# Optimization experiments

Measured on AMD Instinct MI355X. Metric: run time of the kernel, lower is better.

Reference implementation:

```python
"""Hybrid bidirectional encoder trunk (DEPTH layers) applied with the same weights to two request groups.

Each layer:
  h = RMSNorm_pre(x)
  one combined input projection of h -> columns for
     mixer A: global GQA with per-head RMS-normalised q/k and 2-D axial rotary over the token grid
     mixer B: windowed GQA (|t-s| <= 128) with a learned per-head sink logit, 1-D rotary
     mixer C: Hawk/Griffin recurrent branch: centred width-4 depthwise conv -> bidirectional RG-LRU,
              multiplied by a GeLU gate branch
     per-channel merge gates (one D_MODEL-wide sigmoid gate per branch)
  each branch -> its own D_MODEL-wide projection, gated sum, one output projection
  x = x + RMSNorm_post(mixer_out)
  x = x + RMSNorm_post2(SquaredReLU-MLP(RMSNorm_pre2(x)))

Inputs : x_prompt (BATCH, SEQ, D_MODEL), x_sample (DEC_BATCH, DEC_SEQ, D_MODEL), per-layer weights stacked on a
         leading DEPTH axis.
Outputs: (y_prompt (BATCH, SEQ, D_MODEL), y_sample (DEC_BATCH, DEC_SEQ, D_MODEL)).
"""
import jax, jax.numpy as jnp
from jax import lax

D_MODEL = 2048
BATCH = 4
SEQ = 8192
DEPTH = 4
DEC_BATCH = 2
DEC_SEQ = 8192

HEAD_DIM = 128
A_HEADS = 8
A_KV = 2
B_HEADS = 8
B_KV = 2
C_WIDTH = 1024
C_BLOCKS = 8
C_BLOCK_W = C_WIDTH // C_BLOCKS
CONV_W = 4
LRU_C = 8.0
MIX_W = 1024
N_BRANCH = 3
FF = 4 * D_MODEL
WINDOW = 128
Q_BLOCK = 128
GRID_W = 64
ROPE_THETA = 10000.0
EPS = 1e-6

SPLIT_SIZES = (A_HEADS * HEAD_DIM, A_KV * HEAD_DIM, A_KV * HEAD_DIM,
               B_HEADS * HEAD_DIM, B_KV * HEAD_DIM, B_KV * HEAD_DIM,
               C_WIDTH, C_WIDTH, N_BRANCH * D_MODEL)
IN_W = 1024 + 256 + 256 + 1024 + 256 + 256 + 1024 + 1024 + 3 * 2048


def _rms_norm(x, g):
    xf = x.astype(jnp.float32)
    y = xf * lax.rsqrt(jnp.mean(jnp.square(xf), axis=-1, keepdims=True) + EPS)
    return (y * g.astype(jnp.float32)).astype(x.dtype)


def _rope_angles_1d(s):
    t = jnp.arange(s, dtype=jnp.float32)
    inv = ROPE_THETA ** (-jnp.arange(0, HEAD_DIM, 2, dtype=jnp.float32) / HEAD_DIM)
    return t[:, None] * inv[None, :]


def _rope_angles_axial(s):
    rows = s // GRID_W
    row = jnp.repeat(jnp.arange(rows, dtype=jnp.float32), GRID_W)
    col = jnp.tile(jnp.arange(GRID_W, dtype=jnp.float32), rows)
    half = HEAD_DIM // 2
    inv = ROPE_THETA ** (-jnp.arange(0, half, 2, dtype=jnp.float32) / half)
    return jnp.concatenate([row[:, None] * inv[None, :], col[:, None] * inv[None, :]], axis=-1)


def _apply_rope(x, ang):
    cos = jnp.cos(ang)[None, :, None, :]
    sin = jnp.sin(ang)[None, :, None, :]
    x1, x2 = jnp.split(x.astype(jnp.float32), 2, axis=-1)
    return jnp.concatenate([x1 * cos - x2 * sin, x2 * cos + x1 * sin], axis=-1).astype(x.dtype)


def _global_attention(q, k, v):
    b, s, h, d = q.shape
    kvh = k.shape[2]
    g = h // kvh
    nb = s // Q_BLOCK
    scale = d ** -0.5
    qb = q.reshape(b, nb, Q_BLOCK, kvh, g, d).transpose(1, 0, 2, 3, 4, 5)

    def block(qi):
        sc = jnp.einsum('bqhgd,bkhd->bhgqk', qi, k, preferred_element_type=jnp.float32) * scale
        p = jax.nn.softmax(sc, axis=-1)
        return jnp.einsum('bhgqk,bkhd->bqhgd', p.astype(v.dtype), v)

    o = lax.map(block, qb)
    return o.transpose(1, 0, 2, 3, 4, 5).reshape(b, s, h * d)


def _window_attention(q, k, v, sink):
    b, s, h, d = q.shape
    kvh = k.shape[2]
    g = h // kvh
    nb = s // Q_BLOCK
    scale = d ** -0.5
    pad = ((0, 0), (Q_BLOCK, Q_BLOCK), (0, 0), (0, 0))
    kp = jnp.pad(k, pad)
    vp = jnp.pad(v, pad)

    def bands(t):
        return jnp.concatenate(
            [t[:, o * Q_BLOCK: o * Q_BLOCK + s].reshape(b, nb, Q_BLOCK, kvh, d) for o in range(3)], axis=2)

    kb = bands(kp)
    vb = bands(vp)
    qb = q.reshape(b, nb, Q_BLOCK, kvh, g, d)
    sc = jnp.einsum('bnqhgd,bnkhd->bnhgqk', qb, kb, preferred_element_type=jnp.float32) * scale
    blk = jnp.arange(nb)[:, None, None] * Q_BLOCK
    qpos = blk + jnp.arange(Q_BLOCK)[None, :, None]
    kpos = blk - Q_BLOCK + jnp.arange(3 * Q_BLOCK)[None, None, :]
    valid = (jnp.abs(qpos - kpos) <= WINDOW) & (kpos >= 0) & (kpos < s)
    sc = jnp.where(valid[None, :, None, None], sc, -jnp.inf)
    sk = sink.astype(jnp.float32).reshape(kvh, g)[None, None, :, :, None, None]
    m = jnp.maximum(jnp.max(sc, axis=-1, keepdims=True), sk)
    e = jnp.exp(sc - m)
    p = e / (jnp.sum(e, axis=-1, keepdims=True) + jnp.exp(sk - m))
    o = jnp.einsum('bnhgqk,bnkhd->bnqhgd', p.astype(v.dtype), vb)
    return o.reshape(b, s, h * d)


def _lru_combine(c1, c2):
    a1, b1 = c1
    a2, b2 = c2
    return a1 * a2, a2 * b1 + b2


def _rglru_branch(xc, yc, conv_w, conv_b, gate_r_w, gate_r_b, gate_i_w, gate_i_b, lru_lambda):
    b, s, c = xc.shape
    left = CONV_W // 2
    xp = jnp.pad(xc, ((0, 0), (left, CONV_W - 1 - left), (0, 0)))
    u = conv_b
    for j in range(CONV_W):
        u = u + xp[:, j:j + s] * conv_w[j]
    ub = u.reshape(b, s, C_BLOCKS, C_BLOCK_W)
    uf = u.astype(jnp.float32)

    def direction(dd, reverse):
        r = jax.nn.sigmoid((jnp.einsum('bsnc,nce->bsne', ub, gate_r_w[dd]).reshape(b, s, c)
                            + gate_r_b[dd]).astype(jnp.float32))
        i = jax.nn.sigmoid((jnp.einsum('bsnc,nce->bsne', ub, gate_i_w[dd]).reshape(b, s, c)
                            + gate_i_b[dd]).astype(jnp.float32))
        log_a = LRU_C * r * jax.nn.log_sigmoid(lru_lambda[dd].astype(jnp.float32))
        a = jnp.exp(log_a)
        drive = jnp.sqrt(-jnp.expm1(2.0 * log_a)) * (i * uf)
        _, hs = lax.associative_scan(_lru_combine, (a, drive), axis=1, reverse=reverse)
        return hs

    hsum = direction(0, False) + direction(1, True)
    return (hsum * jax.nn.gelu(yc.astype(jnp.float32), approximate=True)).astype(xc.dtype)


def _mixer(h, p):
    b, s, _ = h.shape
    proj = h @ p['w_in']
    parts = []
    off = 0
    for sz in SPLIT_SIZES:
        parts.append(proj[..., off:off + sz])
        off += sz
    qa, ka, va, qb, kb, vb, xc, yc, gates = parts

    ang_ax = _rope_angles_axial(s)
    qa = _apply_rope(_rms_norm(qa.reshape(b, s, A_HEADS, HEAD_DIM), p['q_norm_a']), ang_ax)
    ka = _apply_rope(_rms_norm(ka.reshape(b, s, A_KV, HEAD_DIM), p['k_norm_a']), ang_ax)
    oa = _global_attention(qa, ka, va.reshape(b, s, A_KV, HEAD_DIM))

    ang_1d = _rope_angles_1d(s)
    qb = _apply_rope(qb.reshape(b, s, B_HEADS, HEAD_DIM), ang_1d)
    kb = _apply_rope(kb.reshape(b, s, B_KV, HEAD_DIM), ang_1d)
    ob = _window_attention(qb, kb, vb.reshape(b, s, B_KV, HEAD_DIM), p['sink_b'])

    oc = _rglru_branch(xc, yc, p['conv_w'], p['conv_b'], p['gate_r_w'], p['gate_r_b'],
                       p['gate_i_w'], p['gate_i_b'], p['lru_lambda'])

    g = jax.nn.sigmoid(gates.astype(jnp.float32)).astype(h.dtype).reshape(b, s, N_BRANCH, D_MODEL)
    wb = p['w_branch']
    merged = (g[:, :, 0] * (oa @ wb[0]) + g[:, :, 1] * (ob @ wb[1]) + g[:, :, 2] * (oc @ wb[2]))
    return merged @ p['w_out']


def _mlp(h, w_in, w_out):
    return jnp.square(jax.nn.relu(h @ w_in)) @ w_out


def _trunk(x, layers):
    for p in layers:
        x = x + _rms_norm(_mixer(_rms_norm(x, p['norm_mix_pre']), p), p['norm_mix_post'])
        x = x + _rms_norm(_mlp(_rms_norm(x, p['norm_ffn_pre']), p['w_ffn_in'], p['w_ffn_out']),
                          p['norm_ffn_post'])
    return x


def setup_inputs(seed: int = 0) -> dict:
    key = jax.random.key(seed)
    ks = jax.random.split(key, 24)
    f32 = jnp.float32
    nrm = lambda k, shape, scale: jax.random.normal(k, shape, f32) * scale
    gain = lambda k, shape: 1.0 + 0.05 * jax.random.normal(k, shape, f32)
    a_c = jax.random.uniform(ks[14], (DEPTH, 2, C_WIDTH), f32, 0.9, 0.999)
    a0 = a_c ** (1.0 / LRU_C)
    lru_lambda = jnp.log(a0) - jnp.log1p(-a0)
    return {
        'x_prompt': jax.random.normal(ks[0], (BATCH, SEQ, D_MODEL), f32),
        'x_sample': jax.random.normal(ks[1], (DEC_BATCH, DEC_SEQ, D_MODEL), f32),
        'norm_mix_pre': gain(ks[2], (DEPTH, D_MODEL)),
        'norm_mix_post': gain(ks[3], (DEPTH, D_MODEL)),
        'norm_ffn_pre': gain(ks[4], (DEPTH, D_MODEL)),
        'norm_ffn_post': gain(ks[5], (DEPTH, D_MODEL)),
        'w_in': nrm(ks[6], (DEPTH, D_MODEL, IN_W), D_MODEL ** -0.5),
        'q_norm_a': gain(ks[7], (DEPTH, HEAD_DIM)),
        'k_norm_a': gain(ks[8], (DEPTH, HEAD_DIM)),
        'sink_b': nrm(ks[9], (DEPTH, B_HEADS), 0.5),
        'conv_w': nrm(ks[10], (DEPTH, CONV_W, C_WIDTH), CONV_W ** -0.5),
        'conv_b': nrm(ks[11], (DEPTH, C_WIDTH), 0.01),
        'gate_r_w': nrm(ks[12], (DEPTH, 2, C_BLOCKS, C_BLOCK_W, C_BLOCK_W), C_BLOCK_W ** -0.5),
        'gate_r_b': nrm(ks[13], (DEPTH, 2, C_WIDTH), 0.01),
        'gate_i_w': nrm(ks[15], (DEPTH, 2, C_BLOCKS, C_BLOCK_W, C_BLOCK_W), C_BLOCK_W ** -0.5),
        'gate_i_b': nrm(ks[16], (DEPTH, 2, C_WIDTH), 0.01),
        'lru_lambda': lru_lambda,
        'w_branch': nrm(ks[17], (DEPTH, N_BRANCH, MIX_W, D_MODEL), MIX_W ** -0.5),
        'w_out': nrm(ks[18], (DEPTH, D_MODEL, D_MODEL), D_MODEL ** -0.5),
        'w_ffn_in': nrm(ks[19], (DEPTH, D_MODEL, FF), D_MODEL ** -0.5),
        'w_ffn_out': nrm(ks[20], (DEPTH, FF, D_MODEL), FF ** -0.5),
    }


def reference(x_prompt, x_sample, norm_mix_pre, norm_mix_post, norm_ffn_pre, norm_ffn_post, w_in,
              q_norm_a, k_norm_a, sink_b, conv_w, conv_b, gate_r_w, gate_r_b, gate_i_w, gate_i_b,
              lru_lambda, w_branch, w_out, w_ffn_in, w_ffn_out):
    layers = [dict(norm_mix_pre=norm_mix_pre[l], norm_mix_post=norm_mix_post[l],
                   norm_ffn_pre=norm_ffn_pre[l], norm_ffn_post=norm_ffn_post[l],
                   w_in=w_in[l], q_norm_a=q_norm_a[l], k_norm_a=k_norm_a[l], sink_b=sink_b[l],
                   conv_w=conv_w[l], conv_b=conv_b[l], gate_r_w=gate_r_w[l], gate_r_b=gate_r_b[l],
                   gate_i_w=gate_i_w[l], gate_i_b=gate_i_b[l], lru_lambda=lru_lambda[l],
                   w_branch=w_branch[l], w_out=w_out[l], w_ffn_in=w_ffn_in[l], w_ffn_out=w_ffn_out[l])
              for l in range(DEPTH)]
    y_prompt = _trunk(x_prompt, layers)
    y_sample = _trunk(x_sample, layers)
    return (y_prompt, y_sample)
```

## Files before the change

kernel.hip:

```cpp
#include <hip/hip_runtime.h>
#include <cstdio>
#include <cstdint>

#ifndef PH_MASK
#define PH_MASK 0xFFF
#endif
#ifndef SUBMASK
#define SUBMASK 7
#endif
#ifndef SD_A
#define SD_A 2
#endif
#ifndef SD_B
#define SD_B 1
#endif
#ifndef MK_SINGLE
#define MK_SINGLE 1
#endif

#define LAS __attribute__((address_space(3)))
#define GAS __attribute__((address_space(1)))
#define CAS __attribute__((address_space(4)))
typedef unsigned short bf16;
typedef short bf16x8 __attribute__((ext_vector_type(8)));
typedef short s16x4 __attribute__((ext_vector_type(4)));
typedef float f32x4 __attribute__((ext_vector_type(4)));
typedef float f32x2 __attribute__((ext_vector_type(2)));
typedef float f32x16 __attribute__((ext_vector_type(16)));
typedef unsigned u32x4 __attribute__((ext_vector_type(4)));
typedef unsigned u32x2 __attribute__((ext_vector_type(2)));

constexpr int DM = 2048, SEQ = 8192, NTOK = 49152, TC = 16384, NCHUNK = 3, DEPTH = 4;
constexpr int INW = 11264, PWD = 5120, GWD = 6144, FFD = 8192, MWD = 1024, HD = 128;
constexpr int QA_OFF = 0, KA_OFF = 1024, VA_OFF = 1280, QB_OFF = 1536, KB_OFF = 2560, VB_OFF = 2816, XC_OFF = 3072, YC_OFF = 4096;
constexpr int NPROMPT_TOK = 32768;
constexpr float EPS = 1e-6f;
constexpr int LC = 32, NTCH = SEQ / LC;

constexpr size_t MiB = 1u << 20;
constexpr size_t WS_CTL = 0, CTL_ZERO_BYTES = 1 * MiB;
constexpr size_t WS_WIN = 2 * MiB;
constexpr size_t WS_WBR = 46 * MiB;
constexpr size_t WS_WOUT = 58 * MiB;
constexpr size_t WS_W1 = 66 * MiB;
constexpr size_t WS_W2 = 98 * MiB;
constexpr size_t WS_WG = 130 * MiB;
constexpr size_t WS_SUM = 131 * MiB;
constexpr size_t WS_CAR = 139 * MiB;
constexpr size_t WS_BRS = 143 * MiB;
constexpr size_t WS_H = 207 * MiB;
constexpr size_t WS_P = 271 * MiB;
constexpr size_t WS_G = 431 * MiB;
constexpr size_t WS_O = 623 * MiB;
constexpr size_t WS_END = 719 * MiB;
constexpr int CW_BAR = 4096;

constexpr int LDS_BYTES = 147456;
constexpr int MISC_OFF = 143360;

__device__ __forceinline__ unsigned cvt_pk_bf16(float lo, float hi) { unsigned r; asm volatile("v_cvt_pk_bf16_f32 %0, %1, %2" : "=v"(r) : "v"(lo), "v"(hi)); return r; }
__device__ __forceinline__ float bf_lo(unsigned w) { return __uint_as_float(w << 16); }
__device__ __forceinline__ float bf_hi(unsigned w) { return __uint_as_float(w & 0xffff0000u); }
__device__ __forceinline__ float bf2f(bf16 b) { return __uint_as_float(((unsigned)b) << 16); }
__device__ __forceinline__ float fast_sigmoid(float v) { return __builtin_amdgcn_rcpf(1.0f + __builtin_amdgcn_exp2f(-1.4426950408889634f * v)); }
__device__ __forceinline__ float wave_sum(float v, int lane) {
#pragma unroll
    for (int o = 1; o < 64; o <<= 1) v += __int_as_float(__builtin_amdgcn_ds_bpermute((lane ^ o) << 2, __float_as_int(v)));
    return v;
}

__device__ const double ROPE_F1[64] = {
1.59154943091895346e-01, 1.37822502603982849e-01, 1.19349370211248862e-01, 1.03352296618434064e-01, 8.94994016088910133e-02, 7.75032887553740585e-02, 6.71150830052272551e-02, 5.81192674418762462e-02,
5.03292121044697269e-02, 4.35833029420947638e-02, 3.77415888468699103e-02, 3.26828760272190911e-02, 2.83022152813622411e-02, 2.45087241866802648e-02, 2.12237020815031856e-02, 1.83789966569160986e-02,
1.59154943091895339e-02, 1.37822502603982842e-02, 1.19349370211248869e-02, 1.03352296618434060e-02, 8.94994016088910202e-03, 7.75032887553740654e-03, 6.71150830052272551e-03, 5.81192674418762427e-03,
5.03292121044697286e-03, 4.35833029420947656e-03, 3.77415888468699086e-03, 3.26828760272190893e-03, 2.83022152813622403e-03, 2.45087241866802661e-03, 2.12237020815031847e-03, 1.83789966569160995e-03,
1.59154943091895335e-03, 1.37822502603982846e-03, 1.19349370211248865e-03, 1.03352296618434069e-03, 8.94994016088910115e-04, 7.75032887553740654e-04, 6.71150830052272508e-04, 5.81192674418762427e-04,
5.03292121044697243e-04, 4.35833029420947678e-04, 3.77415888468699086e-04, 3.26828760272190871e-04, 2.83022152813622381e-04, 2.45087241866802661e-04, 2.12237020815031847e-04, 1.83789966569160984e-04,
// ... 271 lines not shown
}
__device__ __forceinline__ int v_st(int k, int c) { const int kk = (k & ~0xC) | ((k & 4) << 1) | ((k & 8) >> 1); return ((kk >> 3) * 4 + (c >> 5)) * 512 + ((kk & 7) * 32 + (c & 31)) * 2; }
__device__ __forceinline__ int v_rd_base(int lane) { return ((lane & 3) << 3) | (((lane >> 2) & 3) << 6) | (((lane >> 4) & 1) << 5) | (((lane >> 5) & 1) << 8); }
constexpr int v_rd_off(int d0, int ks, int half) { return d0 * 512 + ks * 4096 + half * 2048; }
template <int OFF> __device__ __forceinline__ s16x4 tr_read(int vb) {
  s16x4 r; asm volatile("ds_read_b64_tr_b16 %0, %1 offset:%2" : "=&v"(r) : "v"(vb), "i"(OFF) : "memory"); return r;
}
template <int D0> __device__ __forceinline__ void pv_one(f32x16& od, int vb, bf16x8 pa0, bf16x8 pa1, bf16x8 pa2, bf16x8 pa3) {
  const s16x4 l0 = tr_read<v_rd_off(D0, 0, 0)>(vb), h0 = tr_read<v_rd_off(D0, 0, 1)>(vb), l1 = tr_read<v_rd_off(D0, 1, 0)>(vb), h1 = tr_read<v_rd_off(D0, 1, 1)>(vb);
  const s16x4 l2 = tr_read<v_rd_off(D0, 2, 0)>(vb), h2 = tr_read<v_rd_off(D0, 2, 1)>(vb), l3 = tr_read<v_rd_off(D0, 3, 0)>(vb), h3 = tr_read<v_rd_off(D0, 3, 1)>(vb);
  asm volatile("s_waitcnt lgkmcnt(0)" ::: "memory"); SBAR();
#define PK(L, H) (bf16x8){L[0], L[1], L[2], L[3], H[0], H[1], H[2], H[3]}
  od = __builtin_amdgcn_mfma_f32_32x32x16_bf16(pa0, PK(l0, h0), od, 0, 0, 0);
  od = __builtin_amdgcn_mfma_f32_32x32x16_bf16(pa1, PK(l1, h1), od, 0, 0, 0);
  od = __builtin_amdgcn_mfma_f32_32x32x16_bf16(pa2, PK(l2, h2), od, 0, 0, 0);
  od = __builtin_amdgcn_mfma_f32_32x32x16_bf16(pa3, PK(l3, h3), od, 0, 0, 0);
#undef PK
}
__device__ __forceinline__ void pv_d0(f32x16* o, int vb, bf16x8 pa0, bf16x8 pa1, bf16x8 pa2, bf16x8 pa3) {
  pv_one<0>(o[0], vb, pa0, pa1, pa2, pa3); pv_one<1>(o[1], vb, pa0, pa1, pa2, pa3); pv_one<2>(o[2], vb, pa0, pa1, pa2, pa3); pv_one<3>(o[3], vb, pa0, pa1, pa2, pa3);
}

template <int MODE, int SD>
__device__ __forceinline__ void attn_unit(const bf16* __restrict__ Qb, const bf16* __restrict__ Kh, const bf16* __restrict__ Vh, bf16* __restrict__ Ob, int NT, int dq0, float sink, char* lds) {
  int tid_ = threadIdx.x; asm volatile("" : "+v"(tid_));
  const int tid = tid_, wid = tid >> 6, lane = tid & 63, r32 = lane & 31, hi = lane >> 5;
  bf16* V_lds = (bf16*)lds; bf16* K_lds = (bf16*)(lds + 2 * SHM_V);
  float* ws = (float*)(lds + 2 * SHM_V + 2 * SHM_K) + wid * 64; float* li_l = ws; float* al_l = ws + 32;
  float m_reg = MODE ? sink * (1.0f / SCALE) : -1e30f, l_reg = MODE ? 1.0f : 0.0f; f32x16 o[4] = {}; bf16x8 qr[8];
  const bf16* Qw = Qb + (long)(wid * QBLK + r32) * LDQ + hi * 8;
#pragma unroll
  for (int d0 = 0; d0 < 8; ++d0) qr[d0] = *reinterpret_cast<const bf16x8*>(Qw + d0 * 16);
  const int sr = tid >> 4, sc = (tid & 15) * 8, vst0 = v_st(sr, sc), vst1 = v_st(32 + sr, sc);
  const int vb0 = (int)(uintptr_t)V_lds + v_rd_base(lane);
  const int mb0 = dq0 + wid * QBLK + r32 + 128 - 4 * hi;
  struct { bf16x8 vs0, vs1, ks0, ks1; } sr_[SD];
#define SLOAD(i, k0) do { sr_[i].vs0 = *reinterpret_cast<const bf16x8*>(&Vh[(long)((k0) + sr) * LDK + sc]); sr_[i].vs1 = *reinterpret_cast<const bf16x8*>(&Vh[(long)((k0) + 32 + sr) * LDK + sc]); \
    sr_[i].ks0 = *reinterpret_cast<const bf16x8*>(&Kh[(long)((k0) + sr) * LDK + sc]); sr_[i].ks1 = *reinterpret_cast<const bf16x8*>(&Kh[(long)((k0) + 32 + sr) * LDK + sc]); } while (0)
#define SWRITE(b, i) do { *(bf16x8*)((char*)V_lds + (b) * SHM_V + vst0) = sr_[i].vs0;          \
    *(bf16x8*)((char*)V_lds + (b) * SHM_V + vst1) = sr_[i].vs1; int kc = sc * 2;               \
    *(bf16x8*)((char*)K_lds + (b) * SHM_K + KSWZ(sr, kc)) = sr_[i].ks0;                       \
    *(bf16x8*)((char*)K_lds + (b) * SHM_K + KSWZ(32 + sr, kc)) = sr_[i].ks1; } while (0)
#define SWAIT() do { if constexpr (SD == 2) asm volatile("s_waitcnt vmcnt(4)" ::: "memory"); else asm volatile("s_waitcnt vmcnt(0)" ::: "memory"); } while (0)
#define RESC(a) do { if (__any((a) < 1.f)) { if (hi == 0) al_l[r32] = (a); asm volatile("s_waitcnt lgkmcnt(0)" ::: "memory"); \
    _Pragma("unroll") for (int d = 0; d < 4; ++d) _Pragma("unroll") for (int r = 0; r < 16; ++r) o[d][r] *= al_l[crow(r, hi)]; } } while (0)
#define PSM(P0, P1, MN, AL, J) partialSM<MODE != 0>(P0, P1, m_reg, MN, AL, mb0 - 64 * (J))
  f32x16 pA0, pA1, pB0, pB1; float mnA, mnB, alA, alB; bf16x8 pa0, pa1, pa2, pa3;
  constexpr int SE = 0, SO = SD - 1;
  SLOAD(SE, 0); asm volatile("s_waitcnt vmcnt(0)" ::: "memory"); SWRITE(0, SE); __syncthreads();
  qkt(pA0, pA1, K_lds, qr, r32, hi); PSM(pA0, pA1, mnA, alA, 0);
  SLOAD(SO, KVBLK); if constexpr (SD == 2) { if (2 < NT) SLOAD(SE, 2 * KVBLK); }
  SWAIT(); SWRITE(1, SO); __syncthreads();
  for (int j = 1; j + 1 < NT; j += 2) {
    SBAR(); qkt(pB0, pB1, (bf16*)((char*)K_lds + SHM_K), qr, r32, hi);
    finishSM(pA0, pA1, alA, l_reg, pa0, pa1, pa2, pa3); SBAR();
// ... 145 lines not shown
    u32x2* o8 = (u32x2*)orow + lane;
#pragma unroll
    for (int j = 0; j < 8; ++j) { const f32x4 gg = gr[64 * j]; u32x2 w; w.x = cvt_pk_bf16(v[j].x * rstd * gg.x, v[j].y * rstd * gg.y); w.y = cvt_pk_bf16(v[j].z * rstd * gg.z, v[j].w * rstd * gg.w); o8[64 * j] = w; }
}
template <bool SECOND>
__device__ __forceinline__ void resid_norm_row(const float* yrow, const float* xold, float* xout, const float* g1, const float* g2, bf16* hrow, int lane) {
    const f32x4* yr = (const f32x4*)yrow + lane; const f32x4* xr = (const f32x4*)xold + lane; const f32x4* g1r = (const f32x4*)g1 + lane;
    f32x4 v[8]; float s = 0.f;
#pragma unroll
    for (int j = 0; j < 8; ++j) { v[j] = yr[64 * j]; s += (v[j].x * v[j].x + v[j].y * v[j].y) + (v[j].z * v[j].z + v[j].w * v[j].w); }
    const float rstd = 1.0f / sqrtf(wave_sum(s, lane) * (1.0f / DM) + EPS);
    float s2 = 0.f;
#pragma unroll
    for (int j = 0; j < 8; ++j) { const f32x4 gg = g1r[64 * j]; const f32x4 xo = xr[64 * j]; v[j] = xo + v[j] * rstd * gg; ((f32x4*)xout + lane)[64 * j] = v[j];
        s2 += (v[j].x * v[j].x + v[j].y * v[j].y) + (v[j].z * v[j].z + v[j].w * v[j].w); }
    if constexpr (SECOND) {
        const float rstd2 = 1.0f / sqrtf(wave_sum(s2, lane) * (1.0f / DM) + EPS);
        const f32x4* g2r = (const f32x4*)g2 + lane; u32x2* o8 = (u32x2*)hrow + lane;
#pragma unroll
        for (int j = 0; j < 8; ++j) { const f32x4 gg = g2r[64 * j]; u32x2 w; w.x = cvt_pk_bf16(v[j].x * rstd2 * gg.x, v[j].y * rstd2 * gg.y); w.y = cvt_pk_bf16(v[j].z * rstd2 * gg.z, v[j].w * rstd2 * gg.w); o8[64 * j] = w; }
    }
}

__device__ __forceinline__ void rope_token(bf16* prow, int pos, const float* qn, const float* kn, int lane) {
    const double reva = (double)(lane < 32 ? (pos >> 6) : (pos & 63)) * ROPE_FA[lane & 31];
    const double rev1 = (double)pos * ROPE_F1[lane];
    const float fa = (float)(reva - __builtin_floor(reva)), f1 = (float)(rev1 - __builtin_floor(rev1));
    const float ca = __builtin_amdgcn_cosf(fa), sa = __builtin_amdgcn_sinf(fa), c1 = __builtin_amdgcn_cosf(f1), s1 = __builtin_amdgcn_sinf(f1);
    const float qg1 = qn[lane], qg2 = qn[64 + lane], kg1 = kn[lane], kg2 = kn[64 + lane];
#pragma unroll
    for (int h = 0; h < 10; ++h) {
        bf16* p = prow + (h < 8 ? QA_OFF + h * HD : KA_OFF + (h - 8) * HD);
        const float x1 = bf2f(p[lane]), x2 = bf2f(p[64 + lane]);
        const float rstd = 1.0f / sqrtf(wave_sum(x1 * x1 + x2 * x2, lane) * (1.0f / HD) + EPS);
        const float y1 = x1 * rstd * (h < 8 ? qg1 : kg1), y2 = x2 * rstd * (h < 8 ? qg2 : kg2);
        const float o1 = y1 * ca - y2 * sa, o2 = y2 * ca + y1 * sa;
        p[lane] = (bf16)(cvt_pk_bf16(o1, o1) & 0xffffu); p[64 + lane] = (bf16)(cvt_pk_bf16(o2, o2) & 0xffffu);
    }
#pragma unroll
    for (int h = 0; h < 10; ++h) {
        bf16* p = prow + (h < 8 ? QB_OFF + h * HD : KB_OFF + (h - 8) * HD);
        const float x1 = bf2f(p[lane]), x2 = bf2f(p[64 + lane]);
        const float o1 = x1 * c1 - x2 * s1, o2 = x2 * c1 + x1 * s1;
        p[lane] = (bf16)(cvt_pk_bf16(o1, o1) & 0xffffu); p[64 + lane] = (bf16)(cvt_pk_bf16(o2, o2) & 0xffffu);
    }
}

struct CParams { const float* conv_w; const float* conv_b; const float* gate_r_b; const float* gate_i_b; const float* lam; const bf16* WG; };
template <int PASS>
__device__ __forceinline__ void c_unit(LAS unsigned char* lds, const bf16* P, bf16* OC, const CParams& cp, f32x2* SUM, const float* CAR, int seq, int tc, int nb) {
    constexpr int UP = 136;
    LAS bf16* U = (LAS bf16*)lds;
    LAS float* AD = (LAS float*)(lds + 16384);
    int tid_ = threadIdx.x; asm volatile("" : "+v"(tid_));
    const int tid = tid_, wave = tid >> 6, lane = tid & 63;
    {
        const int t = tid >> 4, c8 = (tid & 15) * 8, cg = nb * 128 + c8, ts = tc * LC + t;
        float u8[8];
        { const f32x4 b0 = *(const f32x4*)(cp.conv_b + cg), b1 = *(const f32x4*)(cp.conv_b + cg + 4); u8[0] = b0.x; u8[1] = b0.y; u8[2] = b0.z; u8[3] = b0.w; u8[4] = b1.x; u8[5] = b1.y; u8[6] = b1.z; u8[7] = b1.w; }
#pragma unroll
        for (int j = 0; j < 4; ++j) { const int tt = ts - 2 + j;
            if (tt >= 0 && tt < SEQ) {
                const u32x4 xw = *(const u32x4*)(P + (size_t)(seq * SEQ + tt) * PWD + XC_OFF + cg);
                const f32x4 w0 = *(const f32x4*)(cp.conv_w + j * MWD + cg), w1 = *(const f32x4*)(cp.conv_w + j * MWD + cg + 4);
                u8[0] += bf_lo(xw.x) * w0.x; u8[1] += bf_hi(xw.x) * w0.y; u8[2] += bf_lo(xw.y) * w0.z; u8[3] += bf_hi(xw.y) * w0.w;
                u8[4] += bf_lo(xw.z) * w1.x; u8[5] += bf_hi(xw.z) * w1.y; u8[6] += bf_lo(xw.w) * w1.z; u8[7] += bf_hi(xw.w) * w1.w; } }
        u32x4 w; w.x = cvt_pk_bf16(u8[0], u8[1]); w.y = cvt_pk_bf16(u8[2], u8[3]); w.z = cvt_pk_bf16(u8[4], u8[5]); w.w = cvt_pk_bf16(u8[6], u8[7]);
// ... 87 lines not shown

__global__ void __launch_bounds__(512, 2) mk_fwd(Args args) {
    extern __shared__ __attribute__((aligned(16))) unsigned char lds_raw[];
    LAS unsigned char* lds = (LAS unsigned char*)lds_raw;
    {
        volatile LAS unsigned* MISC = (volatile LAS unsigned*)(lds + MISC_OFF);
        for (int u = threadIdx.x; u < (LDS_BYTES - MISC_OFF) / 4; u += 512) MISC[u] = 0u;
        __syncthreads();
    }
#if MK_SINGLE
    XcdBarrier bar = xcd_barrier_post((unsigned*)(args.ws + WS_CTL) + CW_BAR, (volatile LAS unsigned*)(lds + MISC_OFF) + 8);
#define GRID_BAR() xcd_barrier(bar)
#else
#define GRID_BAR() do {} while (0)
#endif
    const int lo = args.lo, hi = args.hi;
    int step = 0;
#define RUN(k) (lo <= (k) && (k) < hi)
#define SEAM(k) do { if (RUN((k) + 1)) GRID_BAR(); } while (0)
#define PHASE_ENTER() int tid = threadIdx.x; asm volatile("" : "+v"(tid)); int bx = blockIdx.x; asm volatile("" : "+s"(bx)); int G = gridDim.x; asm volatile("" : "+s"(G)); const int NGW = G * 8; (void)NGW; \
    const int lane = tid & 63, wave = __builtin_amdgcn_readfirstlane(tid >> 6), gw = bx * 8 + wave; \
    const CAS Args* ap = (const CAS Args*)__builtin_amdgcn_kernarg_segment_ptr(); asm volatile("" : "+s"(ap)); \
    unsigned char* ws = ap->ws; float* out = ap->out; (void)lane; (void)gw; (void)out; \
    bf16* const H = (bf16*)(ws + WS_H); bf16* const P = (bf16*)(ws + WS_P); float* const Y = (float*)(ws + WS_P); bf16* const GT = (bf16*)(ws + WS_G); bf16* const O = (bf16*)(ws + WS_O); bf16* const HID = (bf16*)(ws + WS_G); \
    (void)H; (void)P; (void)Y; (void)GT; (void)O; (void)HID

    for (int l = 0; l < DEPTH; ++l) {
        { const int k = step++; if (RUN(k) && ((PH_MASK >> 0) & 1)) { PHASE_ENTER(); phase_weights(ap, ws, l, lds, gw, NGW, wave, lane); SEAM(k); } }
        for (int c = 0; c < NCHUNK; ++c) {
            const int row0 = c * TC;
            { const int k = step++; if (RUN(k) && ((PH_MASK >> 1) & 1)) { PHASE_ENTER();
                const float* g = ap->in[2] + (size_t)l * DM;
                for (int m = gw; m < TC; m += NGW) { const int row = row0 + m; const float* xr = (l == 0) ? x_in_row(ap->in[0], ap->in[1], row) : out + (size_t)row * DM; norm_row_to_bf16(xr, g, H + (size_t)m * DM, lane); }
                SEAM(k); } }
            { const int k = step++; if (RUN(k) && ((PH_MASK >> 2) & 1)) { PHASE_ENTER();
                pg8::Gemm g{H, (bf16*)(ws + WS_WIN), DM}; pg8::StaticOrder S; S.init(TC, INW, G, bx); pg8::EpiIn E{P, GT};
                pg8::gemm_phase<pg8::EpiIn, pg8::StaticOrder>(lds, g, S, E);
                SEAM(k); } }
            { const int k = step++; if (RUN(k) && ((PH_MASK >> 3) & 1)) { PHASE_ENTER();
                const float* qn = ap->in[7] + (size_t)l * HD; const float* kn = ap->in[8] + (size_t)l * HD;
                for (int m = gw; m < TC; m += NGW) rope_token(P + (size_t)m * PWD, m & (SEQ - 1), qn, kn, lane);
                CParams cp{ap->in[10] + (size_t)l * 4 * MWD, ap->in[11] + (size_t)l * MWD, ap->in[13] + (size_t)l * 2 * MWD, ap->in[15] + (size_t)l * 2 * MWD, ap->in[16] + (size_t)l * 2 * MWD, (bf16*)(ws + WS_WG)};
                for (int u = bx; u < 2 * NTCH * 8; u += G) { const int nb = u & 7, tc = (u >> 3) & (NTCH - 1), seq = u >> 11; c_unit<1>(lds, P, nullptr, cp, (f32x2*)(ws + WS_SUM), (float*)(ws + WS_CAR), seq, tc, nb); }
                SEAM(k); } }
            { const int k = step++; if (RUN(k) && ((PH_MASK >> 4) & 1)) { PHASE_ENTER(); phase_c2(lds, (f32x2*)(ws + WS_SUM), (float*)(ws + WS_CAR), G, bx); SEAM(k); } }
            { const int k = step++; if (RUN(k) && ((PH_MASK >> 5) & 1)) {
                if (SUBMASK & 1) { PHASE_ENTER(); const int xcd = bx & 7, rank = bx >> 3, nrank = G >> 3; for (int i = rank; i < 64; i += nrank) {
                    const int seq = xcd >> 2, kvh = (xcd >> 1) & 1, head = kvh * 4 + (xcd & 1) * 2 + (i >> 5), qb = i & 31;
                    const bf16* Qb = P + (size_t)(seq * SEQ + qb * 256) * PWD + QA_OFF + head * HD;
                    const bf16* Kh = P + (size_t)(seq * SEQ) * PWD + KA_OFF + kvh * HD; const bf16* Vh = P + (size_t)(seq * SEQ) * PWD + VA_OFF + kvh * HD;
                    att::attn_unit<0, SD_A>(Qb, Kh, Vh, O + (size_t)(seq * SEQ + qb * 256) * MWD + head * HD, SEQ / 64, 0, 0.f, (char*)lds_raw);
                } }
                if (SUBMASK & 2) { PHASE_ENTER(); const int xcd = bx & 7, rank = bx >> 3, nrank = G >> 3; for (int i = rank; i < 64; i += nrank) {
                    const int seq = xcd >> 2, kvh = (xcd >> 1) & 1, head = kvh * 4 + (xcd & 1) * 2 + (i >> 5), qb = i & 31;
                    const int k0 = (qb == 0) ? 0 : qb * 256 - 128, k1 = (qb == 31) ? SEQ : qb * 256 + 384;
                    const bf16* Qb = P + (size_t)(seq * SEQ + qb * 256) * PWD + QB_OFF + head * HD;
                    const bf16* Kh = P + (size_t)(seq * SEQ + k0) * PWD + KB_OFF + kvh * HD; const bf16* Vh = P + (size_t)(seq * SEQ + k0) * PWD + VB_OFF + kvh * HD;
                    att::attn_unit<1, SD_B>(Qb, Kh, Vh, O + (size_t)TC * MWD + (size_t)(seq * SEQ + qb * 256) * MWD + head * HD, (k1 - k0) / 64, qb * 256 - k0, ap->in[9][l * 8 + head], (char*)lds_raw);
                } }
                if (SUBMASK & 4) { PHASE_ENTER();
                CParams cp{ap->in[10] + (size_t)l * 4 * MWD, ap->in[11] + (size_t)l * MWD, ap->in[13] + (size_t)l * 2 * MWD, ap->in[15] + (size_t)l * 2 * MWD, ap->in[16] + (size_t)l * 2 * MWD, (bf16*)(ws + WS_WG)};
                for (int u = bx; u < 2 * NTCH * 8; u += G) { const int nb = u & 7, tc = (u >> 3) & (NTCH - 1), seq = u >> 11; c_unit<3>(lds, P, O + (size_t)2 * TC * MWD, cp, (f32x2*)(ws + WS_SUM), (float*)(ws + WS_CAR), seq, tc, nb); } }
                SEAM(k); } }
            { const int k = step++; if (RUN(k) && ((PH_MASK >> 6) & 1)) { PHASE_ENTER();
                pg8::Gemm g{O, (bf16*)(ws + WS_WBR), MWD}; pg8::BranchOrder S; S.base.init(TC, DM, G, bx); S.npanel = TC / 256;
                pg8::EpiBr E{GT, H, (float*)(ws + WS_BRS) + (size_t)bx * 65536};
                pg8::gemm_phase<pg8::EpiBr, pg8::BranchOrder>(lds, g, S, E);
                SEAM(k); } }
            { const int k = step++; if (RUN(k) && ((PH_MASK >> 7) & 1)) { PHASE_ENTER();
                pg8::Gemm g{H, (bf16*)(ws + WS_WOUT), DM}; pg8::StaticOrder S; S.init(TC, DM, G, bx); pg8::EpiF32 E{Y, DM};
                pg8::gemm_phase<pg8::EpiF32, pg8::StaticOrder>(lds, g, S, E);
                SEAM(k); } }
            { const int k = step++; if (RUN(k) && ((PH_MASK >> 8) & 1)) { PHASE_ENTER();
                const float* g1 = ap->in[3] + (size_t)l * DM; const float* g2 = ap->in[4] + (size_t)l * DM;
                for (int m = gw; m < TC; m += NGW) { const int row = row0 + m; const float* xo = (l == 0) ? x_in_row(ap->in[0], ap->in[1], row) : out + (size_t)row * DM;
                    resid_norm_row<true>(Y + (size_t)m * DM, xo, out + (size_t)row * DM, g1, g2, H + (size_t)m * DM, lane); }
                SEAM(k); } }
            { const int k = step++; if (RUN(k) && ((PH_MASK >> 9) & 1)) { PHASE_ENTER();
                pg8::Gemm g{H, (bf16*)(ws + WS_W1), DM}; pg8::StaticOrder S; S.init(TC, FFD, G, bx); pg8::EpiRelu2 E{HID, FFD};
                pg8::gemm_phase<pg8::EpiRelu2, pg8::StaticOrder>(lds, g, S, E);
                SEAM(k); } }
            { const int k = step++; if (RUN(k) && ((PH_MASK >> 10) & 1)) { PHASE_ENTER();
                pg8::Gemm g{HID, (bf16*)(ws + WS_W2), FFD}; pg8::StaticOrder S; S.init(TC, DM, G, bx); pg8::EpiF32 E{Y, DM};
                pg8::gemm_phase<pg8::EpiF32, pg8::StaticOrder>(lds, g, S, E);
                SEAM(k); } }
            { const int k = step++; if (RUN(k) && ((PH_MASK >> 11) & 1)) { PHASE_ENTER();
                const float* g1 = ap->in[5] + (size_t)l * DM;
                for (int m = gw; m < TC; m += NGW) { const int row = row0 + m; resid_norm_row<false>(Y + (size_t)m * DM, out + (size_t)row * DM, out + (size_t)row * DM, g1, nullptr, nullptr, lane); }
                SEAM(k); } }
        }
    }
#undef RUN
#undef SEAM
}
constexpr int NSTEPS = DEPTH * (1 + NCHUNK * 11);

extern "C" void kernel_launch(void* const* d_in, const int* in_sizes, int n_in, void* d_out, int out_size, void* d_ws, size_t ws_size, hipStream_t stream) {
    static int grid = 0;
    if (grid == 0) {
        if (n_in != 21 || out_size != NTOK * DM || ws_size < WS_END) { fprintf(stderr, "kernel_launch: unexpected shapes (n_in %d out %d ws %zu)\n", n_in, out_size, ws_size); grid = -1; return; }
        int dev = 0, cus = 0, per_cu = 0;
        if (hipGetDevice(&dev) != hipSuccess || hipDeviceGetAttribute(&cus, hipDeviceAttributeMultiprocessorCount, dev) != hipSuccess) { grid = -1; return; }
        if (hipFuncSetAttribute((const void*)mk_fwd, hipFuncAttributeMaxDynamicSharedMemorySize, LDS_BYTES) != hipSuccess) { fprintf(stderr, "kernel_launch: hipFuncSetAttribute failed\n"); grid = -1; return; }
        if (hipOccupancyMaxActiveBlocksPerMultiprocessor(&per_cu, (const void*)mk_fwd, 512, LDS_BYTES) != hipSuccess || per_cu < 1) { fprintf(stderr, "kernel_launch: occupancy query says %d\n", per_cu); }
        (void)hipGetLastError();
        grid = cus;
    }
    if (grid < 0) return;
    if (hipMemsetAsync((char*)d_ws + WS_CTL, 0, CTL_ZERO_BYTES, stream) != hipSuccess) return;
    Args a{};
    for (int i = 0; i < 21; ++i) a.in[i] = (const float*)d_in[i];
    a.out = (float*)d_out; a.ws = (unsigned char*)d_ws;
#if MK_SINGLE
    a.lo = 0; a.hi = NSTEPS;
    hipLaunchKernelGGL(mk_fwd, dim3(grid), dim3(512), LDS_BYTES, stream, a);
#else
    for (int s = 0; s < NSTEPS; ++s) { a.lo = s; a.hi = s + 1; hipLaunchKernelGGL(mk_fwd, dim3(grid), dim3(512), LDS_BYTES, stream, a); }
#endif
// ... 4 lines not shown
```

Measured before the change: 36.95 ms.

## Precompute rope tables, fuse q-norm/rope into attention, fold pre-norm into post-FFN pass

```diff
diff --git a/kernel.hip b/kernel.hip
--- a/kernel.hip
+++ b/kernel.hip
@@ -14,6 +14,10 @@
 #ifndef SD_B
 #define SD_B 1
 #endif
+#ifndef DUP_MASK
+#define DUP_MASK 0
+#endif
+#define NREP(i) (1 + ((DUP_MASK >> (i)) & 1))
 #ifndef MK_SINGLE
 #define MK_SINGLE 1
 #endif
@@ -48,11 +52,13 @@
 constexpr size_t WS_SUM = 131 * MiB;
 constexpr size_t WS_CAR = 139 * MiB;
 constexpr size_t WS_BRS = 143 * MiB;
-constexpr size_t WS_H = 207 * MiB;
+constexpr size_t WS_H = 727 * MiB;
 constexpr size_t WS_P = 271 * MiB;
 constexpr size_t WS_G = 431 * MiB;
 constexpr size_t WS_O = 623 * MiB;
-constexpr size_t WS_END = 719 * MiB;
+constexpr size_t WS_TAB1 = 719 * MiB;
+constexpr size_t WS_TABA = 723 * MiB;
+constexpr size_t WS_END = 919 * MiB;
 constexpr int CW_BAR = 4096;
 
 constexpr int LDS_BYTES = 147456;
@@ -370,7 +376,8 @@
 }
 
 template <int MODE, int SD>
-__device__ __forceinline__ void attn_unit(const bf16* __restrict__ Qb, const bf16* __restrict__ Kh, const bf16* __restrict__ Vh, bf16* __restrict__ Ob, int NT, int dq0, float sink, char* lds) {
+__device__ __forceinline__ void attn_unit(const bf16* __restrict__ Qb, const bf16* __restrict__ Kh, const bf16* __restrict__ Vh, bf16* __restrict__ Ob, int NT, int dq0, float sink, char* lds,
+                                          const f32x2* __restrict__ tab  , const float* __restrict__ gq  ) {
   int tid_ = threadIdx.x; asm volatile("" : "+v"(tid_));
   const int tid = tid_, wid = tid >> 6, lane = tid & 63, r32 = lane & 31, hi = lane >> 5;
   bf16* V_lds = (bf16*)lds; bf16* K_lds = (bf16*)(lds + 2 * SHM_V);
@@ -379,6 +386,39 @@
   const bf16* Qw = Qb + (long)(wid * QBLK + r32) * LDQ + hi * 8;
 #pragma unroll
   for (int d0 = 0; d0 < 8; ++d0) qr[d0] = *reinterpret_cast<const bf16x8*>(Qw + d0 * 16);
+  {
+    float rstd = 1.f;
+    if constexpr (MODE == 0) {
+      float ss = 0.f;
+#pragma unroll
+      for (int d0 = 0; d0 < 8; ++d0) { const u32x4 w = *reinterpret_cast<const u32x4*>(&qr[d0]);
+        const float a0 = bf_lo(w.x), a1 = bf_hi(w.x), a2 = bf_lo(w.y), a3 = bf_hi(w.y), a4 = bf_lo(w.z), a5 = bf_hi(w.z), a6 = bf_lo(w.w), a7 = bf_hi(w.w);
+        ss += (a0 * a0 + a1 * a1) + (a2 * a2 + a3 * a3) + (a4 * a4 + a5 * a5) + (a6 * a6 + a7 * a7); }
+      { auto rr = __builtin_amdgcn_permlane32_swap(__float_as_uint(ss), __float_as_uint(ss), false, false); ss = __uint_as_float(rr[0]) + __uint_as_float(rr[1]); }
+      rstd = 1.0f / sqrtf(ss * (1.0f / D) + EPS);
+    }
+    const f32x4* tp = (const f32x4*)(tab + (wid * QBLK + r32) * 64 + hi * 8);
+#pragma unroll
+    for (int d0 = 0; d0 < 4; ++d0) {
+      const u32x4 w1 = *reinterpret_cast<const u32x4*>(&qr[d0]), w2 = *reinterpret_cast<const u32x4*>(&qr[d0 + 4]);
+      float x1[8] = {bf_lo(w1.x), bf_hi(w1.x), bf_lo(w1.y), bf_hi(w1.y), bf_lo(w1.z), bf_hi(w1.z), bf_lo(w1.w), bf_hi(w1.w)};
+      float x2[8] = {bf_lo(w2.x), bf_hi(w2.x), bf_lo(w2.y), bf_hi(w2.y), bf_lo(w2.z), bf_hi(w2.z), bf_lo(w2.w), bf_hi(w2.w)};
+      if constexpr (MODE == 0) {
+        const f32x4 g1a = *(const f32x4*)(gq + d0 * 16 + hi * 8), g1b = *(const f32x4*)(gq + d0 * 16 + hi * 8 + 4), g2a = *(const f32x4*)(gq + 64 + d0 * 16 + hi * 8), g2b = *(const f32x4*)(gq + 64 + d0 * 16 + hi * 8 + 4);
+        const float g1[8] = {g1a.x, g1a.y, g1a.z, g1a.w, g1b.x, g1b.y, g1b.z, g1b.w}, g2[8] = {g2a.x, g2a.y, g2a.z, g2a.w, g2b.x, g2b.y, g2b.z, g2b.w};
+#pragma unroll
+        for (int e = 0; e < 8; ++e) { x1[e] = x1[e] * rstd * g1[e]; x2[e] = x2[e] * rstd * g2[e]; }
+      }
+      float o1[8], o2[8];
+#pragma unroll
+      for (int e2 = 0; e2 < 4; ++e2) { const f32x4 cs = tp[d0 * 8 + e2];
+        o1[2 * e2] = x1[2 * e2] * cs.x - x2[2 * e2] * cs.y; o2[2 * e2] = x2[2 * e2] * cs.x + x1[2 * e2] * cs.y;
+        o1[2 * e2 + 1] = x1[2 * e2 + 1] * cs.z - x2[2 * e2 + 1] * cs.w; o2[2 * e2 + 1] = x2[2 * e2 + 1] * cs.z + x1[2 * e2 + 1] * cs.w; }
+      u32x4 p1, p2; p1.x = cvt_pk_bf16(o1[0], o1[1]); p1.y = cvt_pk_bf16(o1[2], o1[3]); p1.z = cvt_pk_bf16(o1[4], o1[5]); p1.w = cvt_pk_bf16(o1[6], o1[7]);
+      p2.x = cvt_pk_bf16(o2[0], o2[1]); p2.y = cvt_pk_bf16(o2[2], o2[3]); p2.z = cvt_pk_bf16(o2[4], o2[5]); p2.w = cvt_pk_bf16(o2[6], o2[7]);
+      qr[d0] = *reinterpret_cast<bf16x8*>(&p1); qr[d0 + 4] = *reinterpret_cast<bf16x8*>(&p2);
+    }
+  }
   const int sr = tid >> 4, sc = (tid & 15) * 8, vst0 = v_st(sr, sc), vst1 = v_st(32 + sr, sc);
   const int vb0 = (int)(uintptr_t)V_lds + v_rd_base(lane);
   const int mb0 = dq0 + wid * QBLK + r32 + 128 - 4 * hi;
@@ -570,27 +610,34 @@
     }
 }
 
-__device__ __forceinline__ void rope_token(bf16* prow, int pos, const float* qn, const float* kn, int lane) {
-    const double reva = (double)(lane < 32 ? (pos >> 6) : (pos & 63)) * ROPE_FA[lane & 31];
-    const double rev1 = (double)pos * ROPE_F1[lane];
-    const float fa = (float)(reva - __builtin_floor(reva)), f1 = (float)(rev1 - __builtin_floor(rev1));
-    const float ca = __builtin_amdgcn_cosf(fa), sa = __builtin_amdgcn_sinf(fa), c1 = __builtin_amdgcn_cosf(f1), s1 = __builtin_amdgcn_sinf(f1);
-    const float qg1 = qn[lane], qg2 = qn[64 + lane], kg1 = kn[lane], kg2 = kn[64 + lane];
-#pragma unroll
-    for (int h = 0; h < 10; ++h) {
-        bf16* p = prow + (h < 8 ? QA_OFF + h * HD : KA_OFF + (h - 8) * HD);
+__device__ __forceinline__ void krope_token(bf16* prow, const f32x2* taba, const f32x2* tab1, const float* kn, int lane) {
+    const f32x2 csa = taba[lane], cs1 = tab1[lane];
+    const float kg1 = kn[lane], kg2 = kn[64 + lane];
+#pragma unroll
+    for (int h = 0; h < 2; ++h) {
+        bf16* p = prow + KA_OFF + h * HD;
         const float x1 = bf2f(p[lane]), x2 = bf2f(p[64 + lane]);
         const float rstd = 1.0f / sqrtf(wave_sum(x1 * x1 + x2 * x2, lane) * (1.0f / HD) + EPS);
-        const float y1 = x1 * rstd * (h < 8 ? qg1 : kg1), y2 = x2 * rstd * (h < 8 ? qg2 : kg2);
-        const float o1 = y1 * ca - y2 * sa, o2 = y2 * ca + y1 * sa;
+        const float y1 = x1 * rstd * kg1, y2 = x2 * rstd * kg2;
+        const float o1 = y1 * csa.x - y2 * csa.y, o2 = y2 * csa.x + y1 * csa.y;
         p[lane] = (bf16)(cvt_pk_bf16(o1, o1) & 0xffffu); p[64 + lane] = (bf16)(cvt_pk_bf16(o2, o2) & 0xffffu);
     }
 #pragma unroll
-    for (int h = 0; h < 10; ++h) {
-        bf16* p = prow + (h < 8 ? QB_OFF + h * HD : KB_OFF + (h - 8) * HD);
+    for (int h = 0; h < 2; ++h) {
+        bf16* p = prow + KB_OFF + h * HD;
         const float x1 = bf2f(p[lane]), x2 = bf2f(p[64 + lane]);
-        const float o1 = x1 * c1 - x2 * s1, o2 = x2 * c1 + x1 * s1;
+        const float o1 = x1 * cs1.x - x2 * cs1.y, o2 = x2 * cs1.x + x1 * cs1.y;
         p[lane] = (bf16)(cvt_pk_bf16(o1, o1) & 0xffffu); p[64 + lane] = (bf16)(cvt_pk_bf16(o2, o2) & 0xffffu);
+    }
+}
+__device__ __forceinline__ void rope_tables(f32x2* tab1, f32x2* taba, int gtid, int nthr) {
+    for (int i = gtid; i < SEQ * 64; i += nthr) {
+        const int pos = i >> 6, j = i & 63;
+        const double rev1 = (double)pos * ROPE_F1[j];
+        const double reva = (double)(j < 32 ? (pos >> 6) : (pos & 63)) * ROPE_FA[j & 31];
+        const float f1 = (float)(rev1 - __builtin_floor(rev1)), fa = (float)(reva - __builtin_floor(reva));
+        tab1[i] = (f32x2){__builtin_amdgcn_cosf(f1), __builtin_amdgcn_sinf(f1)};
+        taba[i] = (f32x2){__builtin_amdgcn_cosf(fa), __builtin_amdgcn_sinf(fa)};
     }
 }
 
@@ -724,78 +771,82 @@
     const int lane = tid & 63, wave = __builtin_amdgcn_readfirstlane(tid >> 6), gw = bx * 8 + wave; \
     const CAS Args* ap = (const CAS Args*)__builtin_amdgcn_kernarg_segment_ptr(); asm volatile("" : "+s"(ap)); \
     unsigned char* ws = ap->ws; float* out = ap->out; (void)lane; (void)gw; (void)out; \
-    bf16* const H = (bf16*)(ws + WS_H); bf16* const P = (bf16*)(ws + WS_P); float* const Y = (float*)(ws + WS_P); bf16* const GT = (bf16*)(ws + WS_G); bf16* const O = (bf16*)(ws + WS_O); bf16* const HID = (bf16*)(ws + WS_G); \
-    (void)H; (void)P; (void)Y; (void)GT; (void)O; (void)HID
+    bf16* const P = (bf16*)(ws + WS_P); float* const Y = (float*)(ws + WS_P); bf16* const GT = (bf16*)(ws + WS_G); bf16* const O = (bf16*)(ws + WS_O); bf16* const HID = (bf16*)(ws + WS_G); \
+    (void)P; (void)Y; (void)GT; (void)O; (void)HID
 
     for (int l = 0; l < DEPTH; ++l) {
-        { const int k = step++; if (RUN(k) && ((PH_MASK >> 0) & 1)) { PHASE_ENTER(); phase_weights(ap, ws, l, lds, gw, NGW, wave, lane); SEAM(k); } }
+        { const int k = step++; if (RUN(k) && ((PH_MASK >> 0) & 1)) { PHASE_ENTER(); for (int rep_ = 0; rep_ < NREP(0); ++rep_) phase_weights(ap, ws, l, lds, gw, NGW, wave, lane);
+            if (l == 0) {
+                rope_tables((f32x2*)(ws + WS_TAB1), (f32x2*)(ws + WS_TABA), bx * 512 + tid, G * 512);
+                const float* g = ap->in[2];
+                for (int row = gw; row < NTOK; row += NGW) norm_row_to_bf16(x_in_row(ap->in[0], ap->in[1], row), g, (bf16*)(ws + WS_H) + (size_t)row * DM, lane); }
+            SEAM(k); } }
         for (int c = 0; c < NCHUNK; ++c) {
             const int row0 = c * TC;
-            { const int k = step++; if (RUN(k) && ((PH_MASK >> 1) & 1)) { PHASE_ENTER();
-                const float* g = ap->in[2] + (size_t)l * DM;
-                for (int m = gw; m < TC; m += NGW) { const int row = row0 + m; const float* xr = (l == 0) ? x_in_row(ap->in[0], ap->in[1], row) : out + (size_t)row * DM; norm_row_to_bf16(xr, g, H + (size_t)m * DM, lane); }
-                SEAM(k); } }
+            #define HC ((bf16*)(ws + WS_H) + (size_t)c * TC * DM)
             { const int k = step++; if (RUN(k) && ((PH_MASK >> 2) & 1)) { PHASE_ENTER();
-                pg8::Gemm g{H, (bf16*)(ws + WS_WIN), DM}; pg8::StaticOrder S; S.init(TC, INW, G, bx); pg8::EpiIn E{P, GT};
-                pg8::gemm_phase<pg8::EpiIn, pg8::StaticOrder>(lds, g, S, E);
+                pg8::Gemm g{HC, (bf16*)(ws + WS_WIN), DM}; pg8::StaticOrder S; S.init(TC, INW, G, bx); pg8::EpiIn E{P, GT};
+                for (int rep_ = 0; rep_ < NREP(2); ++rep_) pg8::gemm_phase<pg8::EpiIn, pg8::StaticOrder>(lds, g, S, E);
                 SEAM(k); } }
             { const int k = step++; if (RUN(k) && ((PH_MASK >> 3) & 1)) { PHASE_ENTER();
-                const float* qn = ap->in[7] + (size_t)l * HD; const float* kn = ap->in[8] + (size_t)l * HD;
-                for (int m = gw; m < TC; m += NGW) rope_token(P + (size_t)m * PWD, m & (SEQ - 1), qn, kn, lane);
+                const float* kn = ap->in[8] + (size_t)l * HD;
+                for (int m = gw; m < TC; m += NGW) { const int pos = m & (SEQ - 1); krope_token(P + (size_t)m * PWD, (const f32x2*)(ws + WS_TABA) + pos * 64, (const f32x2*)(ws + WS_TAB1) + pos * 64, kn, lane); }
                 CParams cp{ap->in[10] + (size_t)l * 4 * MWD, ap->in[11] + (size_t)l * MWD, ap->in[13] + (size_t)l * 2 * MWD, ap->in[15] + (size_t)l * 2 * MWD, ap->in[16] + (size_t)l * 2 * MWD, (bf16*)(ws + WS_WG)};
-                for (int u = bx; u < 2 * NTCH * 8; u += G) { const int nb = u & 7, tc = (u >> 3) & (NTCH - 1), seq = u >> 11; c_unit<1>(lds, P, nullptr, cp, (f32x2*)(ws + WS_SUM), (float*)(ws + WS_CAR), seq, tc, nb); }
+                for (int rep_ = 0; rep_ < NREP(3); ++rep_) for (int u = bx; u < 2 * NTCH * 8; u += G) { const int nb = u & 7, tc = (u >> 3) & (NTCH - 1), seq = u >> 11; c_unit<1>(lds, P, nullptr, cp, (f32x2*)(ws + WS_SUM), (float*)(ws + WS_CAR), seq, tc, nb); }
                 SEAM(k); } }
-            { const int k = step++; if (RUN(k) && ((PH_MASK >> 4) & 1)) { PHASE_ENTER(); phase_c2(lds, (f32x2*)(ws + WS_SUM), (float*)(ws + WS_CAR), G, bx); SEAM(k); } }
+            { const int k = step++; if (RUN(k) && ((PH_MASK >> 4) & 1)) { PHASE_ENTER(); for (int rep_ = 0; rep_ < NREP(4); ++rep_) phase_c2(lds, (f32x2*)(ws + WS_SUM), (float*)(ws + WS_CAR), G, bx); SEAM(k); } }
             { const int k = step++; if (RUN(k) && ((PH_MASK >> 5) & 1)) {
-                if (SUBMASK & 1) { PHASE_ENTER(); const int xcd = bx & 7, rank = bx >> 3, nrank = G >> 3; for (int i = rank; i < 64; i += nrank) {
+                if (SUBMASK & 1) { PHASE_ENTER(); const int xcd = bx & 7, rank = bx >> 3, nrank = G >> 3; for (int rep_ = 0; rep_ < NREP(12); ++rep_) for (int i = rank; i < 64; i += nrank) {
                     const int seq = xcd >> 2, kvh = (xcd >> 1) & 1, head = kvh * 4 + (xcd & 1) * 2 + (i >> 5), qb = i & 31;
                     const bf16* Qb = P + (size_t)(seq * SEQ + qb * 256) * PWD + QA_OFF + head * HD;
                     const bf16* Kh = P + (size_t)(seq * SEQ) * PWD + KA_OFF + kvh * HD; const bf16* Vh = P + (size_t)(seq * SEQ) * PWD + VA_OFF + kvh * HD;
-                    att::attn_unit<0, SD_A>(Qb, Kh, Vh, O + (size_t)(seq * SEQ + qb * 256) * MWD + head * HD, SEQ / 64, 0, 0.f, (char*)lds_raw);
+                    att::attn_unit<0, SD_A>(Qb, Kh, Vh, O + (size_t)(seq * SEQ + qb * 256) * MWD + head * HD, SEQ / 64, 0, 0.f, (char*)lds_raw, (const f32x2*)(ws + WS_TABA) + qb * 256 * 64, ap->in[7] + (size_t)l * HD);
                 } }
-                if (SUBMASK & 2) { PHASE_ENTER(); const int xcd = bx & 7, rank = bx >> 3, nrank = G >> 3; for (int i = rank; i < 64; i += nrank) {
+                if (SUBMASK & 2) { PHASE_ENTER(); const int xcd = bx & 7, rank = bx >> 3, nrank = G >> 3; for (int rep_ = 0; rep_ < NREP(13); ++rep_) for (int i = rank; i < 64; i += nrank) {
                     const int seq = xcd >> 2, kvh = (xcd >> 1) & 1, head = kvh * 4 + (xcd & 1) * 2 + (i >> 5), qb = i & 31;
                     const int k0 = (qb == 0) ? 0 : qb * 256 - 128, k1 = (qb == 31) ? SEQ : qb * 256 + 384;
                     const bf16* Qb = P + (size_t)(seq * SEQ + qb * 256) * PWD + QB_OFF + head * HD;
                     const bf16* Kh = P + (size_t)(seq * SEQ + k0) * PWD + KB_OFF + kvh * HD; const bf16* Vh = P + (size_t)(seq * SEQ + k0) * PWD + VB_OFF + kvh * HD;
-                    att::attn_unit<1, SD_B>(Qb, Kh, Vh, O + (size_t)TC * MWD + (size_t)(seq * SEQ + qb * 256) * MWD + head * HD, (k1 - k0) / 64, qb * 256 - k0, ap->in[9][l * 8 + head], (char*)lds_raw);
+                    att::attn_unit<1, SD_B>(Qb, Kh, Vh, O + (size_t)TC * MWD + (size_t)(seq * SEQ + qb * 256) * MWD + head * HD, (k1 - k0) / 64, qb * 256 - k0, ap->in[9][l * 8 + head], (char*)lds_raw, (const f32x2*)(ws + WS_TAB1) + qb * 256 * 64, nullptr);
                 } }
                 if (SUBMASK & 4) { PHASE_ENTER();
                 CParams cp{ap->in[10] + (size_t)l * 4 * MWD, ap->in[11] + (size_t)l * MWD, ap->in[13] + (size_t)l * 2 * MWD, ap->in[15] + (size_t)l * 2 * MWD, ap->in[16] + (size_t)l * 2 * MWD, (bf16*)(ws + WS_WG)};
-                for (int u = bx; u < 2 * NTCH * 8; u += G) { const int nb = u & 7, tc = (u >> 3) & (NTCH - 1), seq = u >> 11; c_unit<3>(lds, P, O + (size_t)2 * TC * MWD, cp, (f32x2*)(ws + WS_SUM), (float*)(ws + WS_CAR), seq, tc, nb); } }
+                for (int rep_ = 0; rep_ < NREP(14); ++rep_) for (int u = bx; u < 2 * NTCH * 8; u += G) { const int nb = u & 7, tc = (u >> 3) & (NTCH - 1), seq = u >> 11; c_unit<3>(lds, P, O + (size_t)2 * TC * MWD, cp, (f32x2*)(ws + WS_SUM), (float*)(ws + WS_CAR), seq, tc, nb); } }
                 SEAM(k); } }
             { const int k = step++; if (RUN(k) && ((PH_MASK >> 6) & 1)) { PHASE_ENTER();
                 pg8::Gemm g{O, (bf16*)(ws + WS_WBR), MWD}; pg8::BranchOrder S; S.base.init(TC, DM, G, bx); S.npanel = TC / 256;
-                pg8::EpiBr E{GT, H, (float*)(ws + WS_BRS) + (size_t)bx * 65536};
-                pg8::gemm_phase<pg8::EpiBr, pg8::BranchOrder>(lds, g, S, E);
+                pg8::EpiBr E{GT, HC, (float*)(ws + WS_BRS) + (size_t)bx * 65536};
+                for (int rep_ = 0; rep_ < NREP(6); ++rep_) pg8::gemm_phase<pg8::EpiBr, pg8::BranchOrder>(lds, g, S, E);
                 SEAM(k); } }
             { const int k = step++; if (RUN(k) && ((PH_MASK >> 7) & 1)) { PHASE_ENTER();
-                pg8::Gemm g{H, (bf16*)(ws + WS_WOUT), DM}; pg8::StaticOrder S; S.init(TC, DM, G, bx); pg8::EpiF32 E{Y, DM};
-                pg8::gemm_phase<pg8::EpiF32, pg8::StaticOrder>(lds, g, S, E);
+                pg8::Gemm g{HC, (bf16*)(ws + WS_WOUT), DM}; pg8::StaticOrder S; S.init(TC, DM, G, bx); pg8::EpiF32 E{Y, DM};
+                for (int rep_ = 0; rep_ < NREP(7); ++rep_) pg8::gemm_phase<pg8::EpiF32, pg8::StaticOrder>(lds, g, S, E);
                 SEAM(k); } }
             { const int k = step++; if (RUN(k) && ((PH_MASK >> 8) & 1)) { PHASE_ENTER();
                 const float* g1 = ap->in[3] + (size_t)l * DM; const float* g2 = ap->in[4] + (size_t)l * DM;
                 for (int m = gw; m < TC; m += NGW) { const int row = row0 + m; const float* xo = (l == 0) ? x_in_row(ap->in[0], ap->in[1], row) : out + (size_t)row * DM;
-                    resid_norm_row<true>(Y + (size_t)m * DM, xo, out + (size_t)row * DM, g1, g2, H + (size_t)m * DM, lane); }
+                    resid_norm_row<true>(Y + (size_t)m * DM, xo, out + (size_t)row * DM, g1, g2, HC + (size_t)m * DM, lane); }
                 SEAM(k); } }
             { const int k = step++; if (RUN(k) && ((PH_MASK >> 9) & 1)) { PHASE_ENTER();
-                pg8::Gemm g{H, (bf16*)(ws + WS_W1), DM}; pg8::StaticOrder S; S.init(TC, FFD, G, bx); pg8::EpiRelu2 E{HID, FFD};
-                pg8::gemm_phase<pg8::EpiRelu2, pg8::StaticOrder>(lds, g, S, E);
+                pg8::Gemm g{HC, (bf16*)(ws + WS_W1), DM}; pg8::StaticOrder S; S.init(TC, FFD, G, bx); pg8::EpiRelu2 E{HID, FFD};
+                for (int rep_ = 0; rep_ < NREP(9); ++rep_) pg8::gemm_phase<pg8::EpiRelu2, pg8::StaticOrder>(lds, g, S, E);
                 SEAM(k); } }
             { const int k = step++; if (RUN(k) && ((PH_MASK >> 10) & 1)) { PHASE_ENTER();
                 pg8::Gemm g{HID, (bf16*)(ws + WS_W2), FFD}; pg8::StaticOrder S; S.init(TC, DM, G, bx); pg8::EpiF32 E{Y, DM};
-                pg8::gemm_phase<pg8::EpiF32, pg8::StaticOrder>(lds, g, S, E);
+                for (int rep_ = 0; rep_ < NREP(10); ++rep_) pg8::gemm_phase<pg8::EpiF32, pg8::StaticOrder>(lds, g, S, E);
                 SEAM(k); } }
             { const int k = step++; if (RUN(k) && ((PH_MASK >> 11) & 1)) { PHASE_ENTER();
                 const float* g1 = ap->in[5] + (size_t)l * DM;
-                for (int m = gw; m < TC; m += NGW) { const int row = row0 + m; resid_norm_row<false>(Y + (size_t)m * DM, out + (size_t)row * DM, out + (size_t)row * DM, g1, nullptr, nullptr, lane); }
+                if (l + 1 < DEPTH) { const float* g2 = ap->in[2] + (size_t)(l + 1) * DM;
+                    for (int m = gw; m < TC; m += NGW) { const int row = row0 + m; resid_norm_row<true>(Y + (size_t)m * DM, out + (size_t)row * DM, out + (size_t)row * DM, g1, g2, HC + (size_t)m * DM, lane); } }
+                else { for (int m = gw; m < TC; m += NGW) { const int row = row0 + m; resid_norm_row<false>(Y + (size_t)m * DM, out + (size_t)row * DM, out + (size_t)row * DM, g1, nullptr, nullptr, lane); } }
                 SEAM(k); } }
         }
     }
 #undef RUN
 #undef SEAM
 }
-constexpr int NSTEPS = DEPTH * (1 + NCHUNK * 11);
+constexpr int NSTEPS = DEPTH * (1 + NCHUNK * 10);
 
 extern "C" void kernel_launch(void* const* d_in, const int* in_sizes, int n_in, void* d_out, int out_size, void* d_ws, size_t ws_size, hipStream_t stream) {
     static int grid = 0;
```

Result: no change. 36.26 ms (-1.9%).
